# Optimization experiments

Hardware: AMD Instinct MI355X
Metric: run time of the kernel (lower is better)

The kernel has to match this reference:

```python
"""Interleaved hybrid streaming-encoder trunk (4 layers).

Layer i uses token mixer (i mod 2): even layers a chunk-causal gMLP spatial
gating unit, odd layers chunked band attention with a learned clipped
relative-position bias. Each layer is pre-RMSNorm + residual, followed by a
pre-RMSNorm SwiGLU FFN + residual. A final RMSNorm closes the trunk.

Inputs:  x (BATCH, SEQ, D_MODEL) float32 plus per-layer parameters.
Output:  (BATCH, SEQ, D_MODEL) float32.
"""
import jax, jax.numpy as jnp
from jax import lax

D_MODEL = 1024
BATCH = 2
SEQ = 8192
DEPTH = 4

CHUNK = 64
N_MIXERS = 2
EPS = 1e-6

SGU_BLOCK = 128
GMLP_HIDDEN = 2 * D_MODEL
SGU_GROUPS = 8
SGU_GROUP_DIM = GMLP_HIDDEN // SGU_GROUPS

N_HEADS = 16
HEAD_DIM = D_MODEL // N_HEADS
LEFT_CHUNKS = 8
BAND = (LEFT_CHUNKS + 1) * CHUNK
REL_MIN = -(CHUNK - 1)
REL_MAX = 128
N_REL = REL_MAX - REL_MIN + 1

D_FF = -(-(8 * D_MODEL) // (3 * 256)) * 256

N_A = (DEPTH + 1) // 2
N_B = DEPTH // 2


def rms_norm(x, g):
    xf = x.astype(jnp.float32)
    y = xf * lax.rsqrt(jnp.mean(xf * xf, axis=-1, keepdims=True) + EPS)
    return (y * g.astype(jnp.float32)).astype(x.dtype)


def gmlp_mixer(h, w_in, v_gain, w_s, b_s, w_out):
    """u * (W_s v + b) with W_s per channel group, block-causal at CHUNK granularity."""
    bsz, seq, _ = h.shape
    uv = jax.nn.gelu(h @ w_in)
    u, v = jnp.split(uv, 2, axis=-1)
    v = rms_norm(v, v_gain)
    nb = seq // SGU_BLOCK
    v = v.reshape(bsz, nb, SGU_BLOCK, SGU_GROUPS, SGU_GROUP_DIM)
    pos = jnp.arange(SGU_BLOCK)
    mask = (pos[None, :] // CHUNK) <= (pos[:, None] // CHUNK)
    w = w_s * mask.astype(w_s.dtype)[None]
    v = jnp.einsum('gpq,bnqgc->bnpgc', w, v) + b_s.T[None, None, :, :, None]
    y = u * v.reshape(bsz, seq, GMLP_HIDDEN)
    return y @ w_out


def chunk_attention(h, w_qkv, rel_bias, w_out):
    """Each CHUNK of queries attends to its own chunk and LEFT_CHUNKS previous chunks."""
    bsz, seq, _ = h.shape
    nc = seq // CHUNK
    qkv = (h @ w_qkv).reshape(bsz, seq, 3, N_HEADS, HEAD_DIM)
    q, k, v = qkv[:, :, 0], qkv[:, :, 1], qkv[:, :, 2]
    pad = LEFT_CHUNKS * CHUNK
    kp = jnp.pad(k, ((0, 0), (pad, 0), (0, 0), (0, 0)))
    vp = jnp.pad(v, ((0, 0), (pad, 0), (0, 0), (0, 0)))
    qi = jnp.arange(CHUNK)[:, None]
    kj = jnp.arange(BAND)[None, :]
    rel_idx = jnp.clip(qi - (kj - pad), REL_MIN, REL_MAX) - REL_MIN
    bias = rel_bias[:, rel_idx].astype(jnp.float32)
    scale = HEAD_DIM ** -0.5

    def one_chunk(c):
        start = c * CHUNK
        qc = lax.dynamic_slice_in_dim(q, start, CHUNK, axis=1)
        kc = lax.dynamic_slice_in_dim(kp, start, BAND, axis=1)
        vc = lax.dynamic_slice_in_dim(vp, start, BAND, axis=1)
        s = jnp.einsum('bqhd,bkhd->bhqk', qc, kc).astype(jnp.float32) * scale + bias
        valid = kj >= pad - start
        s = jnp.where(valid[None, None], s, -jnp.inf)
        p = jax.nn.softmax(s, axis=-1).astype(vc.dtype)
        return jnp.einsum('bhqk,bkhd->bqhd', p, vc)

    o = lax.map(one_chunk, jnp.arange(nc))
    o = jnp.moveaxis(o, 0, 1).reshape(bsz, seq, N_HEADS * HEAD_DIM)
    return o @ w_out


def swiglu(h, w_gate, w_up, w_down):
    return (jax.nn.silu(h @ w_gate) * (h @ w_up)) @ w_down


def setup_inputs(seed: int = 0) -> dict:
    key = jax.random.key(seed)
    ks = jax.random.split(key, 16)
    f32 = jnp.float32

    def nrm(k, shape, scale):
        return jax.random.normal(k, shape, f32) * scale

    return {
        "x": jax.random.normal(ks[0], (BATCH, SEQ, D_MODEL), f32),
        "norm_mix_g": 1.0 + nrm(ks[1], (DEPTH, D_MODEL), 0.05),
        "norm_ffn_g": 1.0 + nrm(ks[2], (DEPTH, D_MODEL), 0.05),
        "final_g": 1.0 + nrm(ks[3], (D_MODEL,), 0.05),
        "a_w_in": nrm(ks[4], (N_A, D_MODEL, 2 * GMLP_HIDDEN), D_MODEL ** -0.5),
        "a_v_gain": 1.0 + nrm(ks[5], (N_A, GMLP_HIDDEN), 0.05),
        "a_w_s": nrm(ks[6], (N_A, SGU_GROUPS, SGU_BLOCK, SGU_BLOCK), 0.5 * SGU_BLOCK ** -0.5),
        "a_b_s": 1.0 + nrm(ks[7], (N_A, SGU_GROUPS, SGU_BLOCK), 0.1),
        "a_w_out": nrm(ks[8], (N_A, GMLP_HIDDEN, D_MODEL), GMLP_HIDDEN ** -0.5),
        "b_w_qkv": nrm(ks[9], (N_B, D_MODEL, 3 * N_HEADS * HEAD_DIM), D_MODEL ** -0.5),
        "b_rel_bias": nrm(ks[10], (N_B, N_HEADS, N_REL), 0.5),
        "b_w_out": nrm(ks[11], (N_B, N_HEADS * HEAD_DIM, D_MODEL), (N_HEADS * HEAD_DIM) ** -0.5),
        "ffn_w_gate": nrm(ks[12], (DEPTH, D_MODEL, D_FF), D_MODEL ** -0.5),
        "ffn_w_up": nrm(ks[13], (DEPTH, D_MODEL, D_FF), D_MODEL ** -0.5),
        "ffn_w_down": nrm(ks[14], (DEPTH, D_FF, D_MODEL), D_FF ** -0.5),
    }


def reference(x, norm_mix_g, norm_ffn_g, final_g, a_w_in, a_v_gain, a_w_s, a_b_s,
              a_w_out, b_w_qkv, b_rel_bias, b_w_out, ffn_w_gate, ffn_w_up, ffn_w_down):
    for i in range(DEPTH):
        j = i // N_MIXERS
        hn = rms_norm(x, norm_mix_g[i])
        if i % N_MIXERS == 0:
            x = x + gmlp_mixer(hn, a_w_in[j], a_v_gain[j], a_w_s[j], a_b_s[j], a_w_out[j])
        else:
            x = x + chunk_attention(hn, b_w_qkv[j], b_rel_bias[j], b_w_out[j])
        hn = rms_norm(x, norm_ffn_g[i])
        x = x + swiglu(hn, ffn_w_gate[i], ffn_w_up[i], ffn_w_down[i])
    return rms_norm(x, final_g)
```

## Files before the change

kernel.hip:

```cpp
#include <hip/hip_runtime.h>
#include <cstdio>
#include <cstdint>
#ifndef PROBE
#define PROBE 0
#endif
namespace pg8 {
#define PG8_LAS __attribute__((address_space(3)))
typedef unsigned short bf16_t;
typedef short bf16x8 __attribute__((ext_vector_type(8)));
typedef float f32x4 __attribute__((ext_vector_type(4)));
typedef unsigned u32x4 __attribute__((ext_vector_type(4)));
constexpr int BM = 256, BK = 64, HALF = 128, HTB = HALF * BK * 2  , STAGE_BYTES = 8 * HTB, NXCD = 8, WGM = 8;

__host__ __device__ __forceinline__ int lds_byte(int r, int c) { const int st = (r >> 4) * 2 + (c >> 5), rr = r & 15, cc = c & 31, ob = rr * 64 + cc * 2; return st * 1024 + (ob ^ (((ob >> 9) & 1) << 5)); }
__host__ __device__ __forceinline__ void stage_rc(int b, int& R, int& C) { const int st = b / 1024, sb = b % 1024, swz = sb ^ (((sb >> 9) & 1) << 5); R = (st >> 1) * 16 + swz / 64; C = (st & 1) * 32 + (swz % 64) / 2; }
__host__ __device__ __forceinline__ int perm32(int rho) { const int n = rho >> 4, i = rho & 15; return 8 * (i >> 2) + 4 * n + (i & 3); }

struct Unit { int pm, pn, hf; };
struct Gemm { const bf16_t* A; const bf16_t* Bt; int M, N, K, lda; };

struct StaticOrder {
    int nM, nN, nwg, G, c;
    __host__ __device__ void init(int M, int N, int G_, int c_) { nM = M / BM; nN = N / BM; nwg = nM * nN; G = G_; c = c_; }
    __host__ __device__ bool next(int i, Unit& u) const {
// ... 201 lines not shown
        voffA[i] = (unsigned)(R * g.lda + C) * 2u; voffB[i] = (unsigned)(Rb * K + C) * 2u; }
    const size_t kstep = (size_t)(BK * 2);
    const size_t hstep = (size_t)HALF * K * 2;
    const size_t tstep = 2 * hstep; const size_t hstepA = (size_t)HALF * g.lda * 2, tstepA = 2 * hstepA;
    const unsigned ldsw = (unsigned)wid * 1024u;
    const int aoff = lds_byte(wr * 64 + fr, fq * 8), boff = lds_byte(wc * 32 + fr, fq * 8);
#define PG8_SA(b, h) (((b) * 2 + (h)) * HTB)
#define PG8_SB(b, h) ((4 + (b) * 2 + (h)) * HTB)
#define PG8_STAGE(bufoff, gbase, voff) do { _Pragma("unroll") for (int _i = 0; _i < 2; ++_i) \
        __builtin_amdgcn_global_load_lds((const unsigned*)((const char*)(gbase) + (voff)[_i]), (PG8_LAS unsigned*)(lds + (bufoff) + ldsw + _i * 8192), 16, 0, 0); } while (0)
#define PG8_LDA(dst, b, h) do { _Pragma("unroll") for (int m = 0; m < 4; ++m) _Pragma("unroll") for (int k = 0; k < 2; ++k) dst[m][k] = *(const PG8_LAS bf16x8*)(lds + PG8_SA(b, h) + aoff + m * 2048 + k * 1024); } while (0)
#define PG8_LDB(dst, b, h) do { _Pragma("unroll") for (int n = 0; n < 2; ++n) _Pragma("unroll") for (int k = 0; k < 2; ++k) dst[n][k] = *(const PG8_LAS bf16x8*)(lds + PG8_SB(b, h) + boff + n * 2048 + k * 1024); } while (0)
#define PG8_MMA(ai, bj, At, Bt) do { __builtin_amdgcn_s_setprio(1); _Pragma("unroll") for (int m = 0; m < 4; ++m) _Pragma("unroll") for (int n = 0; n < 2; ++n) _Pragma("unroll") for (int k = 0; k < 2; ++k) \
        acc[ai][bj][m][n] = __builtin_amdgcn_mfma_f32_16x16x32_bf16(Bt[n][k], At[m][k], acc[ai][bj][m][n], 0, 0, 0); __builtin_amdgcn_s_setprio(0); } while (0)
#define PG8_WAIT_V(n) asm volatile("s_waitcnt vmcnt(" #n ")" ::: "memory")
#define PG8_WAIT_L(n) asm volatile("s_waitcnt lgkmcnt(" #n ")" ::: "memory")
#define PG8_BAR __builtin_amdgcn_s_barrier()
#define PG8_SCHED __builtin_amdgcn_sched_barrier(0)
    Unit cur, nxt; int ui = 0;
    if (!S.next(0, cur)) return;
    f32x4 acc[2][2][4][2];
#pragma unroll
    for (int a = 0; a < 2; ++a)
#pragma unroll
        for (int b = 0; b < 2; ++b)
#pragma unroll
            for (int m = 0; m < 4; ++m)
#pragma unroll
                for (int n = 0; n < 2; ++n) acc[a][b][m][n] = (f32x4){0.f, 0.f, 0.f, 0.f};
    bf16x8 At[4][2], B0[2][2], B1[2][2];
    const char* cA = (const char*)g.A + (size_t)cur.pm * tstepA; const char* cB = (const char*)g.Bt + (size_t)S.brow(cur) * K * 2;
    S.a_ready(cur);
    if constexpr (SP2) {
        PG8_STAGE(PG8_SB(0, 0), cB, voffB); PG8_STAGE(PG8_SB(0, 1), cB + hstep, voffB); PG8_STAGE(PG8_SA(0, 0), cA, voffA); PG8_STAGE(PG8_SA(0, 1), cA + hstepA, voffA);
        if (wr == 1) PG8_BAR;
        PG8_WAIT_V(2); PG8_BAR;
        PG8_STAGE(PG8_SB(1, 0), cB + kstep, voffB); PG8_STAGE(PG8_SA(1, 0), cA + kstep, voffA); PG8_STAGE(PG8_SB(1, 1), cB + hstep + kstep, voffB);
        PG8_WAIT_V(6); PG8_BAR;
    } else {
        PG8_STAGE(PG8_SB(0, 0), cB, voffB); PG8_STAGE(PG8_SA(0, 0), cA, voffA); PG8_STAGE(PG8_SB(0, 1), cB + hstep, voffB); PG8_STAGE(PG8_SA(0, 1), cA + hstepA, voffA);
        if (wr == 1) PG8_BAR;
        PG8_WAIT_V(4); PG8_BAR;
        PG8_STAGE(PG8_SB(1, 0), cB + kstep, voffB); PG8_STAGE(PG8_SA(1, 0), cA + kstep, voffA); PG8_STAGE(PG8_SB(1, 1), cB + hstep + kstep, voffB);
        PG8_WAIT_V(6); PG8_BAR;
    }
    for (;;) {
        const bool has_next = S.next(ui + 1, nxt);
        const char* nA = has_next ? (const char*)g.A + (size_t)nxt.pm * tstepA : cA; const char* nB = has_next ? (const char*)g.Bt + (size_t)S.brow(nxt) * K * 2 : cB;
        const bool full = !(Sched::HAS_HALF && cur.hf);
        const int ntl = (PROBE == 9 && Epi::PROBE_TWICE) ? 2 * nt : nt;
        for (int t = 0; t < ntl; t += 2) {
            const bool last = (t == ntl - 2);
            const int t1 = (t + 1 >= nt) ? t + 1 - nt : t + 1, t2 = (t + 2 >= nt) ? t + 2 - nt : t + 2;
            const char* a1 = cA + (size_t)t1 * kstep;
            const char* a2 = last ? nA : cA + (size_t)t2 * kstep; const char* b2 = last ? nB : cB + (size_t)t2 * kstep;
            const char* a3 = a2 + kstep; const char* b3 = b2 + kstep;
            if (last && has_next) S.a_ready(nxt);
            if constexpr (SP2) {
            PG8_LDB(B0, 0, 0); if (full) PG8_LDB(B1, 0, 1); PG8_SCHED; PG8_LDA(At, 0, 0); PG8_STAGE(PG8_SA(1, 1), a1 + hstepA, voffA);
            PG8_WAIT_V(8); PG8_WAIT_L(0); PG8_BAR; PG8_MMA(0, 0, At, B0); if (full) PG8_MMA(0, 1, At, B1); PG8_BAR; PG8_SCHED;
            PG8_LDA(At, 0, 1); PG8_STAGE(PG8_SB(0, 0), b2, voffB); PG8_STAGE(PG8_SB(0, 1), b2 + hstep, voffB); PG8_STAGE(PG8_SA(0, 0), a2, voffA);
            PG8_WAIT_V(8); PG8_WAIT_L(0); PG8_BAR; PG8_MMA(1, 0, At, B0); if (full) PG8_MMA(1, 1, At, B1); PG8_BAR; PG8_SCHED;
            PG8_LDB(B0, 1, 0); if (full) PG8_LDB(B1, 1, 1); PG8_SCHED; PG8_LDA(At, 1, 0); PG8_STAGE(PG8_SA(0, 1), a2 + hstepA, voffA);
            PG8_WAIT_V(8); PG8_WAIT_L(0); PG8_BAR; PG8_MMA(0, 0, At, B0); if (full) PG8_MMA(0, 1, At, B1); PG8_BAR; PG8_SCHED;
            PG8_LDA(At, 1, 1); PG8_STAGE(PG8_SB(1, 0), b3, voffB); PG8_STAGE(PG8_SB(1, 1), b3 + hstep, voffB); PG8_STAGE(PG8_SA(1, 0), a3, voffA);
            PG8_WAIT_V(8); PG8_WAIT_L(0); PG8_BAR; PG8_MMA(1, 0, At, B0); if (full) PG8_MMA(1, 1, At, B1); PG8_BAR; PG8_SCHED;
            } else {
            PG8_LDB(B0, 0, 0); PG8_SCHED; PG8_LDA(At, 0, 0); PG8_STAGE(PG8_SA(1, 1), a1 + hstepA, voffA);
            PG8_WAIT_L(8); PG8_BAR; PG8_WAIT_L(0); PG8_MMA(0, 0, At, B0); PG8_BAR; PG8_SCHED;
            PG8_LDB(B1, 0, 1); PG8_STAGE(PG8_SB(0, 0), b2, voffB);
            PG8_BAR; PG8_WAIT_L(0); if (full) PG8_MMA(0, 1, At, B1); PG8_BAR;
            PG8_LDA(At, 0, 1); PG8_STAGE(PG8_SA(0, 0), a2, voffA);
            PG8_BAR; PG8_WAIT_L(0); PG8_MMA(1, 0, At, B0); PG8_BAR; PG8_SCHED;
            PG8_STAGE(PG8_SB(0, 1), b2 + hstep, voffB);
            PG8_WAIT_V(6); PG8_BAR; if (full) PG8_MMA(1, 1, At, B1); PG8_BAR;
            PG8_LDB(B0, 1, 0); PG8_SCHED; PG8_LDA(At, 1, 0); PG8_STAGE(PG8_SA(0, 1), a2 + hstepA, voffA);
            PG8_WAIT_L(8); PG8_BAR; PG8_WAIT_L(0); PG8_MMA(0, 0, At, B0); PG8_BAR; PG8_SCHED;
            PG8_LDB(B1, 1, 1); PG8_STAGE(PG8_SB(1, 0), b3, voffB);
            PG8_BAR; PG8_WAIT_L(0); if (full) PG8_MMA(0, 1, At, B1); PG8_BAR;
            PG8_LDA(At, 1, 1); PG8_STAGE(PG8_SA(1, 0), a3, voffA);
            PG8_BAR; PG8_WAIT_L(0); PG8_MMA(1, 0, At, B0); PG8_BAR; PG8_SCHED;
            PG8_STAGE(PG8_SB(1, 1), b3 + hstep, voffB);
            PG8_WAIT_V(6); PG8_BAR; if (full) PG8_MMA(1, 1, At, B1); PG8_BAR;
            }
        }
        if constexpr (ALIGN_EPI) { if (wr == 0) PG8_BAR; }
        if constexpr (!Epi::AFTER_DRAIN) { E(acc, cur, wr, wc, fr, fq); if (PROBE == 8 && Epi::PROBE_TWICE) { asm volatile("" ::: "memory"); E(acc, cur, wr, wc, fr, fq); } S.done(cur); }
        if (!has_next) break;
#pragma unroll
        for (int a = 0; a < 2; ++a)
#pragma unroll
            for (int b = 0; b < 2; ++b)
#pragma unroll
                for (int m = 0; m < 4; ++m)
#pragma unroll
                    for (int n = 0; n < 2; ++n) acc[a][b][m][n] = (f32x4){0.f, 0.f, 0.f, 0.f};
        cur = nxt; cA = nA; cB = nB; ++ui;
        if constexpr (ALIGN_EPI) { if (wr == 1) PG8_BAR; }
    }
    PG8_WAIT_V(0);
    if constexpr (!ALIGN_EPI) { if (wr == 0) PG8_BAR; }
    PG8_BAR;
    if constexpr (Epi::AFTER_DRAIN) { E.fused(acc, cur, wr, wc, fr, fq, lds, wid, lane); S.done(cur); }
#undef PG8_SA
#undef PG8_SB
#undef PG8_STAGE
#undef PG8_LDA
#undef PG8_LDB
#undef PG8_MMA
#undef PG8_WAIT_V
#undef PG8_WAIT_L
#undef PG8_BAR
#undef PG8_SCHED
}
}

constexpr int NWAVES = 8;
constexpr int BATCH = 2, SEQ = 8192, D = 1024, DEPTH = 4, M = BATCH * SEQ;
constexpr int GH = 2048, GH2 = 4096, SGU_G = 8, SGU_P = 128, SGU_C = 256;
constexpr int NH = 16, HD = 64, NREL = 192, CHUNK = 64;
constexpr int FF = 2816, FF2 = 5632, FF_NFULL = 20;
constexpr float EPS = 1e-6f;
constexpr float LOG2E = 1.4426950408889634f;
constexpr float QSCALE = 0.125f * LOG2E;

#ifndef MK_PER_PHASE
#define MK_PER_PHASE 0
#endif
constexpr int N_PHASES = 22;

constexpr size_t MiB = 1u << 20;
constexpr size_t WS_CTL = 0, CTL_ZERO_BYTES = 64 * 1024;
constexpr size_t WS_XSS = 1 * MiB;
constexpr size_t WS_VSS = 2 * MiB;
constexpr size_t WS_W = 4 * MiB;
constexpr size_t WS_XB = 110 * MiB;
constexpr size_t WS_ACT = 142 * MiB;
constexpr size_t WS_END = 270 * MiB;
constexpr size_t WO_IN = 0, WO_AOUT = 8388608, WO_QKV = 12582912, WO_BOUT = 18874368, WO_GU = 20971520, WO_DN = 44040192, WO_END = 55574528;
static_assert(WS_W + WO_END * 2 <= WS_XB && WS_XB + (size_t)M * D * 2 <= WS_ACT && WS_ACT + (size_t)M * GH2 * 2 <= WS_END, "d_ws map");
constexpr int CW_BAR = 1024;

constexpr int RING_OFF = 0, RING_BYTES = 131072;
constexpr int LDSCTL_OFF = RING_BYTES, MISC_OFF = LDSCTL_OFF + 320, RSTAB_OFF = LDSCTL_OFF + 1024;
constexpr int LDS_BYTES = 147456;
static_assert(MISC_OFF + 128 <= LDS_BYTES, "LDS map");

#define GAS __attribute__((address_space(1)))
#define LAS __attribute__((address_space(3)))
typedef unsigned short bf16;
typedef unsigned v4u __attribute__((ext_vector_type(4)));
typedef unsigned v2u __attribute__((ext_vector_type(2)));
typedef float f32x4 __attribute__((ext_vector_type(4)));
typedef float f32x16 __attribute__((ext_vector_type(16)));
typedef short bf16x8 __attribute__((ext_vector_type(8)));
typedef short s16x4 __attribute__((ext_vector_type(4)));
typedef GAS unsigned gu32;
#define RLX_AGENT __ATOMIC_RELAXED, __HIP_MEMORY_SCOPE_AGENT
#define LDS_WAIT() asm volatile("s_waitcnt lgkmcnt(0)" ::: "memory")
#define VM_WAIT() asm volatile("s_waitcnt vmcnt(0)" ::: "memory")
__device__ __forceinline__ unsigned pk2(float lo, float hi) { return pg8::cvt_pk_bf16(lo, hi); }
__device__ __forceinline__ float bf_lo(unsigned w) { return __uint_as_float(w << 16); }
__device__ __forceinline__ float bf_hi(unsigned w) { return __uint_as_float(w & 0xffff0000u); }
__device__ __forceinline__ float wave_sum(float v) {
#pragma unroll
    for (int o = 1; o < 64; o <<= 1) v += __shfl_xor(v, o);
    return v;
}
#define XB_TMO      128
#define XB_XCNT(j)  (256  + 64 * (j))
#define XB_XSUB(j)  (1280 + 64 * (j))
#define XB_XGEN(j)  (2304 + 64 * (j))
#define XB_TOP      3328
#define XB_TOPGEN   3392
#define XCD_BAR_WORDS 3456
#define XB_SPIN_CAP (1u << 18)

__device__ __forceinline__ unsigned xb_ld(unsigned* p)              { return __hip_atomic_load(p, __ATOMIC_RELAXED, __HIP_MEMORY_SCOPE_AGENT); }
__device__ __forceinline__ unsigned xb_add(unsigned* p, unsigned v) { return __hip_atomic_fetch_add(p, v, __ATOMIC_RELAXED, __HIP_MEMORY_SCOPE_AGENT); }
__device__ __forceinline__ unsigned xb_xcc_id() { return (unsigned)__builtin_amdgcn_s_getreg((3 << 11) | 20) & 0xFu; }
#define XB_SPIN(cond, bar) do { unsigned _sp = 0; while (cond) { __builtin_amdgcn_s_sleep(1); \
    if ((++_sp & 255u) == 0u) { if (xb_ld(&(bar)[XB_TMO])) break; if (_sp > XB_SPIN_CAP) { atomicAdd(&(bar)[XB_TMO], 1u); break; } } } } while (0)

struct XcdBarrier {
    unsigned* bar; unsigned x;
    volatile LAS unsigned* st;
};

__device__ __forceinline__ XcdBarrier xcd_barrier_post(unsigned* bar, volatile LAS unsigned* st) {
    XcdBarrier b; b.bar = bar; b.x = xb_xcc_id(); b.st = st;
    if (threadIdx.x == 0) (void)xb_add(&bar[XB_XCNT(b.x)], 1u);
    return b;
}
__device__ __forceinline__ void xcd_barrier_complete(unsigned* bar, unsigned x, unsigned& nloc, unsigned& nx) {
    const unsigned G = gridDim.x * gridDim.y * gridDim.z;
    unsigned sum, cnt, mine, sp = 0u;
    for (;;) {
        sum = 0u; cnt = 0u; mine = 0u;
#pragma unroll
        for (unsigned j = 0; j < 16; ++j) { const unsigned c = xb_ld(&bar[XB_XCNT(j)]); sum += c; cnt += (c > 0u) ? 1u : 0u; mine = (j == x) ? c : mine; }
        if (sum == G) break;
        __builtin_amdgcn_s_sleep(1);
        if ((++sp & 255u) == 0u) { if (xb_ld(&bar[XB_TMO])) break; if (sp > XB_SPIN_CAP) { atomicAdd(&bar[XB_TMO], 1u); break; } }
    }
    nloc = mine > 0u ? mine : 1u; nx = cnt > 0u ? cnt : 1u;
}

__device__ __forceinline__ void xcd_barrier(const XcdBarrier& b) {
    asm volatile("s_waitcnt vmcnt(0)" ::: "memory");
    __syncthreads();
    if (threadIdx.x == 0) {
        const unsigned bx_ = xb_xcc_id();
        unsigned* bar = b.bar; asm volatile("" : "+s"(bar));
        __builtin_amdgcn_s_waitcnt(0);
        unsigned nloc = b.st[0], nx = b.st[1];
        if (nloc == 0u) { xcd_barrier_complete(bar, bx_, nloc, nx); b.st[0] = nloc; b.st[1] = nx; }
        const unsigned old = xb_add(&bar[XB_XSUB(bx_)], 1u);
        const unsigned gen = old / nloc;
        if (old + 1u == (gen + 1u) * nloc) {
            __builtin_amdgcn_fence(__ATOMIC_RELEASE, "agent");
            asm volatile("s_waitcnt vmcnt(0)" ::: "memory");
            const unsigned og = xb_add(&bar[XB_TOP], 1u);
            const unsigned tg = og / nx;
            if (og + 1u == (tg + 1u) * nx) xb_add(&bar[XB_TOPGEN], 1u);
            else XB_SPIN(xb_ld(&bar[XB_TOPGEN]) == tg, bar);
            __builtin_amdgcn_fence(__ATOMIC_ACQUIRE, "agent");
            xb_add(&bar[XB_XGEN(bx_)], 1u);
            asm volatile("s_waitcnt vmcnt(0)" ::: "memory");
        } else {
            XB_SPIN(xb_ld(&bar[XB_XGEN(bx_)]) == gen, bar);
            __builtin_amdgcn_fence(__ATOMIC_ACQUIRE, "agent");
            asm volatile("s_waitcnt vmcnt(0)" ::: "memory");
        }
    }
    __syncthreads();
}

__device__ __forceinline__ void p0_transpose_item(const float* W, const float* gain, int K, int N, bf16* WT, int drow0, bool sp, int k0, int n0, LAS unsigned* scr, int lane) {
    const int kp = lane >> 4, n4 = lane & 15;
    f32x4 w[8][2];
    const float* src = W + (size_t)(k0 + 2 * kp) * N + n0 + 4 * n4;
#pragma unroll
    for (int i = 0; i < 8; ++i) { w[i][0] = *(const f32x4*)(src + (size_t)(8 * i) * N); w[i][1] = *(const f32x4*)(src + (size_t)(8 * i + 1) * N); }
    if (gain) {
#pragma unroll
        for (int i = 0; i < 8; ++i) { const float g0 = gain[k0 + 8 * i + 2 * kp], g1 = gain[k0 + 8 * i + 2 * kp + 1]; w[i][0] = w[i][0] * g0; w[i][1] = w[i][1] * g1; }
    }
#pragma unroll
    for (int i = 0; i < 8; ++i)
#pragma unroll
        for (int e = 0; e < 4; ++e) scr[(4 * n4 + e) * 33 + 4 * i + kp] = pk2(w[i][0][e], w[i][1][e]);
    LDS_WAIT(); asm volatile("" ::: "memory");
    const int c = lane & 7;
#pragma unroll
    for (int jn = 0; jn < 8; ++jn) { const int n = (lane >> 3) + 8 * jn; const LAS unsigned* s = scr + n * 33 + 4 * c;
        v4u o; o.x = s[0]; o.y = s[1]; o.z = s[2]; o.w = s[3];
        const int dr = sp ? ((n >> 4) * 32 + ((n & 15) >> 2) * 8 + (n & 3)) : n;
        pg8::store16(WT + (size_t)(drow0 + dr) * K + k0 + 8 * c, o); }
    LDS_WAIT(); asm volatile("" ::: "memory");
}
struct Ptrs {
    const float *x, *norm_mix_g, *norm_ffn_g, *final_g, *a_w_in, *a_v_gain, *a_w_s, *a_b_s, *a_w_out, *b_w_qkv, *b_rel_bias, *b_w_out, *ffn_w_gate, *ffn_w_up, *ffn_w_down;
    float* out; bf16* wt; bf16* xb; bf16* act; float* xss; float* vss;
};
__device__ __forceinline__ void p0_prologue(const Ptrs& P, LAS unsigned char* lds, int vcu, int G, int wave, int lane) {
    LAS unsigned* scr = (LAS unsigned*)(lds + RING_OFF + wave * 16384);
    const int gw = vcu * NWAVES + wave, NGW = G * NWAVES;
    constexpr int I_IN = 16 * 64, I_AOUT = 32 * 16, I_QKV = 16 * 48, I_BOUT = 16 * 16, I_GU = 16 * 44, I_DN = 44 * 16;
    constexpr int NITEMS = 2 * I_IN + 2 * I_AOUT + 2 * I_QKV + 2 * I_BOUT + 8 * I_GU + 4 * I_DN;
    for (int it = gw; it < NITEMS; it += NGW) {
        int r = it; const float* W; const float* gain = nullptr; bf16* dst; int K, N, mode = 0;
        if (r < 2 * I_IN) { const int j = r / I_IN; r -= j * I_IN; W = P.a_w_in + (size_t)j * D * GH2; gain = P.norm_mix_g + (2 * j) * D; K = D; N = GH2; dst = P.wt + WO_IN + (size_t)j * D * GH2; }
        else if ((r -= 2 * I_IN) < 2 * I_AOUT) { const int j = r / I_AOUT; r -= j * I_AOUT; W = P.a_w_out + (size_t)j * GH * D; K = GH; N = D; dst = P.wt + WO_AOUT + (size_t)j * GH * D; }
        else if ((r -= 2 * I_AOUT) < 2 * I_QKV) { const int j = r / I_QKV; r -= j * I_QKV; W = P.b_w_qkv + (size_t)j * D * 3 * D; gain = P.norm_mix_g + (2 * j + 1) * D; K = D; N = 3 * D; dst = P.wt + WO_QKV + (size_t)j * D * 3 * D; }
        else if ((r -= 2 * I_QKV) < 2 * I_BOUT) { const int j = r / I_BOUT; r -= j * I_BOUT; W = P.b_w_out + (size_t)j * D * D; K = D; N = D; dst = P.wt + WO_BOUT + (size_t)j * D * D; }
        else if ((r -= 2 * I_BOUT) < 4 * I_GU) { const int i = r / I_GU; r -= i * I_GU; W = P.ffn_w_gate + (size_t)i * D * FF; gain = P.norm_ffn_g + i * D; K = D; N = FF; dst = P.wt + WO_GU + (size_t)i * D * FF2; mode = 1; }
        else if ((r -= 4 * I_GU) < 4 * I_GU) { const int i = r / I_GU; r -= i * I_GU; W = P.ffn_w_up + (size_t)i * D * FF; gain = P.norm_ffn_g + i * D; K = D; N = FF; dst = P.wt + WO_GU + (size_t)i * D * FF2; mode = 2; }
        else { r -= 4 * I_GU; const int i = r / I_DN; r -= i * I_DN; W = P.ffn_w_down + (size_t)i * FF * D; K = FF; N = D; dst = P.wt + WO_DN + (size_t)i * FF * D; }
        const int nblk = N / 64, kb = r / nblk, nb = r % nblk, k0 = 64 * kb, n0 = 64 * nb;
        const bool sp = (mode != 0) && (n0 >= FF_NFULL * 128);
        const int drow0 = (mode == 0) ? n0 : sp ? (FF_NFULL * 256 + ((n0 - FF_NFULL * 128) >> 6) * 128 + (mode == 2 ? 4 : 0)) : ((n0 >> 7) * 256 + (n0 & 127) + (mode == 2 ? 128 : 0));
        p0_transpose_item(W, gain, K, N, dst, drow0, sp, k0, n0, scr, lane);
    }
    for (int m = gw; m < M; m += 2 * NGW) {
        const int m2 = (m + NGW < M) ? m + NGW : m;
        const GAS f32x4* xr = (const GAS f32x4*)(P.x + (size_t)m * D) + lane; const GAS f32x4* xr2 = (const GAS f32x4*)(P.x + (size_t)m2 * D) + lane; f32x4 v[4], v2[4]; float s = 0.f, s2 = 0.f;
#pragma unroll
        for (int j = 0; j < 4; ++j) { v[j] = xr[64 * j]; v2[j] = xr2[64 * j]; }
#pragma unroll
        for (int j = 0; j < 4; ++j) { s += (v[j].x * v[j].x + v[j].y * v[j].y) + (v[j].z * v[j].z + v[j].w * v[j].w); s2 += (v2[j].x * v2[j].x + v2[j].y * v2[j].y) + (v2[j].z * v2[j].z + v2[j].w * v2[j].w); }
        s = wave_sum(s); s2 = wave_sum(s2);
        GAS unsigned long long* o8 = (GAS unsigned long long*)(P.xb + (size_t)m * D) + lane; GAS unsigned long long* o82 = (GAS unsigned long long*)(P.xb + (size_t)m2 * D) + lane;
#pragma unroll
        for (int j = 0; j < 4; ++j) { o8[64 * j] = (unsigned long long)pk2(v[j].x, v[j].y) | ((unsigned long long)pk2(v[j].z, v[j].w) << 32);
            o82[64 * j] = (unsigned long long)pk2(v2[j].x, v2[j].y) | ((unsigned long long)pk2(v2[j].z, v2[j].w) << 32); }
        if (lane < pg8::NSLOT_X) { P.xss[(size_t)m * pg8::NSLOT_X + lane] = (lane == 0) ? s : 0.f; P.xss[(size_t)m2 * pg8::NSLOT_X + lane] = (lane == 0) ? s2 : 0.f; }
    }
}

constexpr int SP_A_PITCH = 272, SP_V_PITCH = 528;
constexpr int SP_A_OFF = 0, SP_V_OFF = 36864, SP_R_OFF = 106496;
typedef short v4i16_t __attribute__((ext_vector_type(4)));
__device__ __forceinline__ s16x4 tr_read(const LAS unsigned char* p) { return __builtin_bit_cast(s16x4, __builtin_amdgcn_ds_read_tr16_b64_v4i16((LAS v4i16_t*)p)); }
template <bool DRY> __device__ __forceinline__ void spatial_phase(const Ptrs& P, int j, LAS unsigned char* lds, int vcu, int G, int tid, int wave, int lane) {
    asm volatile("" : "+v"(tid), "+v"(lane));
    bf16* uv = P.act;
    LAS unsigned char* Aimg = lds + SP_A_OFF; LAS unsigned char* Vimg = lds + SP_V_OFF; LAS float* rsL = (LAS float*)(lds + SP_R_OFF);
    const int fr = lane & 15, fq = lane >> 4;
    for (int unit = vcu; unit < (M / SGU_P) * SGU_G; unit += G) {
        const int nb = unit >> 3, g = unit & 7, row0 = nb * SGU_P;
        if (tid < SGU_P) { const f32x4* p = (const f32x4*)(P.vss + (size_t)(row0 + tid) * pg8::NSLOT_V); float s = 0.f;
#pragma unroll
            for (int k = 0; k < 8; ++k) { const f32x4 v = p[k]; s += (v[0] + v[1]) + (v[2] + v[3]); }
            rsL[tid] = __builtin_amdgcn_rsqf(s * (1.0f / GH) + EPS); }
        { v4u t[8];
#pragma unroll
            for (int i = 0; i < 8; ++i) { const int pc = tid + 512 * i, q = pc >> 5, ch = pc & 31; t[i] = *(const v4u*)(uv + (size_t)(row0 + q) * GH2 + GH + g * SGU_C + ch * 8); }
#pragma unroll
            for (int i = 0; i < 8; ++i) { const int pc = tid + 512 * i, q = pc >> 5, ch = pc & 31; *(LAS v4u*)(Vimg + q * SP_V_PITCH + ch * 16) = t[i]; } }
        __syncthreads();
        { const float* ws = P.a_w_s + ((size_t)j * SGU_G + g) * SGU_P * SGU_P;
#pragma unroll
            for (int i = 0; i < 4; ++i) { const int e = tid + 512 * i, p = e >> 4, q0 = (e & 15) * 8;
                const f32x4 w0 = *(const f32x4*)(ws + p * SGU_P + q0), w1 = *(const f32x4*)(ws + p * SGU_P + q0 + 4);
                const f32x4 r0 = *(const LAS f32x4*)(rsL + q0), r1 = *(const LAS f32x4*)(rsL + q0 + 4);
                v4u o; o.x = pk2(w0[0] * r0[0], w0[1] * r0[1]); o.y = pk2(w0[2] * r0[2], w0[3] * r0[3]); o.z = pk2(w1[0] * r1[0], w1[1] * r1[1]); o.w = pk2(w1[2] * r1[2], w1[3] * r1[3]);
                *(LAS v4u*)(Aimg + p * SP_A_PITCH + q0 * 2) = o; } }
        __syncthreads();
        bf16x8 vf[2][4];
        { const LAS unsigned char* vb = Vimg + (8 * fq + ((lane & 15) >> 2)) * SP_V_PITCH + (32 * wave + 8 * (lane & 3)) * 2;
#pragma unroll
            for (int ks = 0; ks < 4; ++ks)
#pragma unroll
                for (int n = 0; n < 2; ++n) { const s16x4 lo = tr_read(vb + ks * 32 * SP_V_PITCH + n * 8), hi = tr_read(vb + ks * 32 * SP_V_PITCH + 4 * SP_V_PITCH + n * 8);
                    vf[n][ks] = (bf16x8){lo[0], lo[1], lo[2], lo[3], hi[0], hi[1], hi[2], hi[3]}; } }
        const int cc = g * SGU_C + 32 * wave + 8 * fq;
        const f32x4 gn0 = *(const f32x4*)(P.a_v_gain + (size_t)j * GH + cc), gn1 = *(const f32x4*)(P.a_v_gain + (size_t)j * GH + cc + 4);
#pragma unroll
        for (int pt = 0; pt < 8; ++pt) {
            f32x4 a0 = {0.f, 0.f, 0.f, 0.f}, a1 = {0.f, 0.f, 0.f, 0.f};
            const LAS unsigned char* ab = Aimg + (16 * pt + fr) * SP_A_PITCH + (8 * fq) * 2;
#pragma unroll
            for (int ks = 0; ks < 4; ++ks) if (ks < (pt < 4 ? 2 : 4)) { const bf16x8 af = *(const LAS bf16x8*)(ab + ks * 64);
                a0 = __builtin_amdgcn_mfma_f32_16x16x32_bf16(vf[0][ks], af, a0, 0, 0, 0); a1 = __builtin_amdgcn_mfma_f32_16x16x32_bf16(vf[1][ks], af, a1, 0, 0, 0); }
            const int p = 16 * pt + fr; bf16* up = uv + (size_t)(row0 + p) * GH2 + cc;
            const float b = P.a_b_s[((size_t)j * SGU_G + g) * SGU_P + p];
            const v4u u8 = *(const v4u*)up;
            v4u o;
            o.x = pk2(bf_lo(u8.x) * (gn0[0] * a0[0] + b), bf_hi(u8.x) * (gn0[1] * a0[1] + b)); o.y = pk2(bf_lo(u8.y) * (gn0[2] * a0[2] + b), bf_hi(u8.y) * (gn0[3] * a0[3] + b));
            o.z = pk2(bf_lo(u8.z) * (gn1[0] * a1[0] + b), bf_hi(u8.z) * (gn1[1] * a1[1] + b)); o.w = pk2(bf_lo(u8.w) * (gn1[2] * a1[2] + b), bf_hi(u8.w) * (gn1[3] * a1[3] + b));
            if (DRY) *(v4u*)(P.xb + (size_t)(row0 + p) * D + (g & 3) * SGU_C + 32 * wave + 8 * fq) = o; else pg8::store16(up, o);
        }
        __syncthreads();
    }
}

constexpr int AT_K = 0, AT_V = 16384, AT_BT = 32768, AT_WS = 33792, AT_OST = 36864;
constexpr float ATT_THR = 8.0f;
__device__ __forceinline__ int crow(int r, int hi) { return (r & 3) + 8 * (r >> 2) + 4 * hi; }
#define MX3(a, b, c) __builtin_fmaxf(__builtin_fmaxf((a), (b)), (c))
template <bool DRY> __device__ __forceinline__ void attn_phase(const Ptrs& P, int j, LAS unsigned char* lds, int vcu, int G, int tid, int wave, int lane) {
    asm volatile("" : "+v"(tid), "+v"(lane));
    bf16* Q = P.act; const bf16* Kt = P.act + (size_t)M * D; const bf16* Vt = P.act + (size_t)2 * M * D;
    const int r32 = lane & 31, hi = lane >> 5, ci = wave >> 1, qh = wave & 1;
    LAS float* bt = (LAS float*)(lds + AT_BT); LAS float* wsf = (LAS float*)(lds + AT_WS) + wave * 64;
    for (int unit = vcu; unit < BATCH * NH * (SEQ / 256); unit += G) {
        const int bh = unit >> 5, cq = unit & 31, b = bh >> 4, h = bh & 15;
        const size_t rowbase = (size_t)b * SEQ;
        if (tid < NREL) bt[tid] = P.b_rel_bias[((size_t)j * NH + h) * NREL + tid] * LOG2E;
        const size_t qrow = rowbase + (size_t)(4 * cq + ci) * CHUNK + 32 * qh;
        const int s_lo = (4 * cq >= 8) ? 0 : 8 - 4 * cq;
        const long trow0 = (long)rowbase + (long)(4 * cq - 8) * CHUNK;
        const bf16* ksrc = Kt + (trow0 + lane) * D + h * HD + wave * 8;
        const bf16* vsrc = Vt + (trow0 + 16 * (wave & 3) + (lane >> 2)) * D + h * HD + (wave >> 2) * 32 + (lane & 3) * 8;
#define ATT_DMA(t) do { const int sl_ = ((t) & 1) * 8192; \
            __builtin_amdgcn_global_load_lds((const unsigned*)(ksrc + (long)(t) * CHUNK * D), (LAS unsigned*)(lds + AT_K + sl_ + wave * 1024), 16, 0, 0); \
            __builtin_amdgcn_global_load_lds((const unsigned*)(vsrc + (long)(t) * CHUNK * D), (LAS unsigned*)(lds + AT_V + sl_ + wave * 1024), 16, 0, 0); } while (0)
        ATT_DMA(s_lo);
        bf16x8 qr[4];
#pragma unroll
        for (int d0 = 0; d0 < 4; ++d0) qr[d0] = *(const bf16x8*)(Q + (qrow + r32) * D + h * HD + d0 * 16 + hi * 8);
        float mhat = 0.f, lrun = 0.f; f32x16 o0 = {}, o1 = {};
        const int s_first = (ci > s_lo) ? ci : s_lo;
        for (int s = s_lo; s < 12; ++s) {
            asm volatile("s_waitcnt vmcnt(0)" ::: "memory");
            __syncthreads();
            if (s + 1 < 12) ATT_DMA(s + 1);
            const int delta = ci + 8 - s;
            if (delta >= 0 && delta <= 8) {
                const LAS unsigned char* Ks = lds + AT_K + (s & 1) * 8192; const LAS unsigned char* Vs = lds + AT_V + (s & 1) * 8192;
                f32x16 p0, p1;
                { const float c0 = ((delta >= 3) ? bt[NREL - 1] : 0.f) - mhat;
#pragma unroll
                    for (int r = 0; r < 16; ++r) { p0[r] = c0; p1[r] = c0; } }
                { const LAS unsigned char* kb = Ks + hi * 1024 + r32 * 16;
#pragma unroll
                    for (int d0 = 0; d0 < 4; ++d0) { const bf16x8 k0 = *(const LAS bf16x8*)(kb + d0 * 2048), k1 = *(const LAS bf16x8*)(kb + d0 * 2048 + 512);
                        p0 = __builtin_amdgcn_mfma_f32_32x32x16_bf16(k0, qr[d0], p0, 0, 0, 0); p1 = __builtin_amdgcn_mfma_f32_32x32x16_bf16(k1, qr[d0], p1, 0, 0, 0); } }
                if (delta < 3) {
                    const int base = 64 * delta + 32 * qh + r32 + 63;
#pragma unroll
                    for (int r = 0; r < 16; ++r) { const int k0 = crow(r, hi); int i0 = base - k0, i1 = base - k0 - 32; i0 = i0 > NREL - 1 ? NREL - 1 : i0; i1 = i1 > NREL - 1 ? NREL - 1 : i1; i0 = i0 < 0 ? 0 : i0; i1 = i1 < 0 ? 0 : i1;
                        p0[r] += bt[i0]; p1[r] += bt[i1]; }
                }
                float rm;
                { float a = MX3(p0[0], p0[1], p1[0]), c = MX3(p0[2], p0[3], p1[1]); a = MX3(a, p1[2], p1[3]);
#pragma unroll
                    for (int r = 4; r < 16; r += 4) { a = MX3(a, p0[r], p0[r + 1]); c = MX3(c, p0[r + 2], p0[r + 3]); a = MX3(a, p1[r], p1[r + 1]); c = MX3(c, p1[r + 2], p1[r + 3]); }
                    rm = __builtin_fmaxf(a, c);
                    auto rr = __builtin_amdgcn_permlane32_swap(__float_as_uint(rm), __float_as_uint(rm), false, false); rm = __builtin_fmaxf(__uint_as_float(rr[0]), __uint_as_float(rr[1])); }
                if (s == s_first) {
                    mhat = rm;
#pragma unroll
                    for (int r = 0; r < 16; ++r) { p0[r] -= rm; p1[r] -= rm; }
                } else if (__any(rm > ATT_THR)) {
                    const float dl = __builtin_fmaxf(rm, 0.f); mhat += dl;
#pragma unroll
                    for (int r = 0; r < 16; ++r) { p0[r] -= dl; p1[r] -= dl; }
                    const float f = __builtin_amdgcn_exp2f(-dl); lrun *= f;
                    if (hi == 0) wsf[r32] = f;
#pragma unroll
                    for (int r = 0; r < 16; ++r) { const float fr_ = wsf[crow(r, hi)]; o0[r] *= fr_; o1[r] *= fr_; }
                }
                float psum = 0.f;
#pragma unroll
                for (int r = 0; r < 16; ++r) { p0[r] = __builtin_amdgcn_exp2f(p0[r]); p1[r] = __builtin_amdgcn_exp2f(p1[r]); psum += p0[r] + p1[r]; }
                lrun += psum;
                v4u pw[4];
                pw[0] = (v4u){pk2(p0[0], p0[1]), pk2(p0[2], p0[3]), pk2(p0[4], p0[5]), pk2(p0[6], p0[7])};
                pw[1] = (v4u){pk2(p0[8], p0[9]), pk2(p0[10], p0[11]), pk2(p0[12], p0[13]), pk2(p0[14], p0[15])};
                pw[2] = (v4u){pk2(p1[0], p1[1]), pk2(p1[2], p1[3]), pk2(p1[4], p1[5]), pk2(p1[6], p1[7])};
                pw[3] = (v4u){pk2(p1[8], p1[9]), pk2(p1[10], p1[11]), pk2(p1[12], p1[13]), pk2(p1[14], p1[15])};
                const LAS unsigned char* vb = Vs + ((lane >> 4) & 1) * 32 + (lane & 3) * 8 + (4 * hi + ((lane & 15) >> 2)) * 64;
#pragma unroll
                for (int ks = 0; ks < 4; ++ks) { const bf16x8 pa = __builtin_bit_cast(bf16x8, pw[ks]);
                    { const s16x4 lo = tr_read(vb + ks * 1024), hh = tr_read(vb + ks * 1024 + 512); const bf16x8 vfr = (bf16x8){lo[0], lo[1], lo[2], lo[3], hh[0], hh[1], hh[2], hh[3]};
                        o0 = __builtin_amdgcn_mfma_f32_32x32x16_bf16(pa, vfr, o0, 0, 0, 0); }
                    { const s16x4 lo = tr_read(vb + 4096 + ks * 1024), hh = tr_read(vb + 4096 + ks * 1024 + 512); const bf16x8 vfr = (bf16x8){lo[0], lo[1], lo[2], lo[3], hh[0], hh[1], hh[2], hh[3]};
                        o1 = __builtin_amdgcn_mfma_f32_32x32x16_bf16(pa, vfr, o1, 0, 0, 0); } }
            }
        }
#undef ATT_DMA
        { auto rr = __builtin_amdgcn_permlane32_swap(__float_as_uint(lrun), __float_as_uint(lrun), false, false); lrun = __uint_as_float(rr[0]) + __uint_as_float(rr[1]); }
        if (hi == 0) wsf[32 + r32] = lrun;
        { LAS bf16* stg = (LAS bf16*)(lds + AT_OST) + wave * 2048;
#pragma unroll
            for (int r = 0; r < 16; ++r) { const int orow = crow(r, hi); const float rl = __builtin_amdgcn_rcpf(wsf[32 + orow]);
                stg[orow * 64 + r32] = (bf16)(pk2(o0[r] * rl, 0.f) & 0xffffu); stg[orow * 64 + 32 + r32] = (bf16)(pk2(o1[r] * rl, 0.f) & 0xffffu); }
            bf16* Ow = (DRY ? P.xb : Q) + qrow * D + h * HD;
#pragma unroll
            for (int i = 0; i < 4; ++i) { const int row = i * 8 + (lane >> 3), ch = lane & 7; const v4u v = *(const LAS v4u*)(stg + row * 64 + ch * 8); *(v4u*)(Ow + (size_t)row * D + ch * 8) = v; } }
        __syncthreads();
    }
}
#undef MX3

__device__ __forceinline__ void final_phase(const Ptrs& P, int vcu, int G, int wave, int lane) {
    asm volatile("" : "+v"(lane));
    const int gw = vcu * NWAVES + wave, NGW = G * NWAVES;
    f32x4 gn[4];
#pragma unroll
    for (int j = 0; j < 4; ++j) gn[j] = ((const f32x4*)P.final_g)[lane + 64 * j];
    for (int m = gw; m < M; m += NGW) {
        const f32x4 sv = *(const f32x4*)(P.xss + (size_t)m * pg8::NSLOT_X + (lane & 3) * 4);
        float s = (sv[0] + sv[1]) + (sv[2] + sv[3]); s += __shfl_xor(s, 1); s += __shfl_xor(s, 2);
        const float r = __builtin_amdgcn_rsqf(s * (1.0f / D) + EPS);
        const GAS v2u* xr = (const GAS v2u*)(P.xb + (size_t)m * D) + lane;
        GAS f32x4* orow = (GAS f32x4*)(P.out + (size_t)m * D) + lane;
#pragma unroll
        for (int j = 0; j < 4; ++j) { const v2u w = xr[64 * j]; const f32x4 v = {bf_lo(w.x), bf_hi(w.x), bf_lo(w.y), bf_hi(w.y)}; orow[64 * j] = v * r * gn[j]; }
    }
}

__device__ __forceinline__ int launder_s(int x) { asm volatile("" : "+s"(x)); return x; }
struct Args { const float* in[15]; float* out; unsigned char* ws; int ph_lo, ph_hi; };
static_assert(sizeof(Args) == 17 * 8 + 8, "Args has no padding");
__global__ void __launch_bounds__(NWAVES * 64, 2) trunk_fwd(Args args) {
    extern __shared__ __attribute__((aligned(16))) unsigned char lds_raw[];
    LAS unsigned char* lds = (LAS unsigned char*)lds_raw;
    volatile LAS unsigned* MISC = (volatile LAS unsigned*)(lds + MISC_OFF);
    const int tid = threadIdx.x, lane = tid & 63, wave = __builtin_amdgcn_readfirstlane(tid >> 6);
    const int G = gridDim.x; const int bx = blockIdx.x; const int vcu = (G % 8 == 0) ? (bx % 8) * (G / 8) + bx / 8 : bx;
    unsigned char* ws = args.ws;
    gu32* ctl = (gu32*)(ws + WS_CTL);
    Ptrs P;
    P.x = args.in[0]; P.norm_mix_g = args.in[1]; P.norm_ffn_g = args.in[2]; P.final_g = args.in[3]; P.a_w_in = args.in[4]; P.a_v_gain = args.in[5]; P.a_w_s = args.in[6]; P.a_b_s = args.in[7];
    P.a_w_out = args.in[8]; P.b_w_qkv = args.in[9]; P.b_rel_bias = args.in[10]; P.b_w_out = args.in[11]; P.ffn_w_gate = args.in[12]; P.ffn_w_up = args.in[13]; P.ffn_w_down = args.in[14];
    P.out = args.out; P.wt = (bf16*)(ws + WS_W); P.xb = (bf16*)(ws + WS_XB); P.act = (bf16*)(ws + WS_ACT); P.xss = (float*)(ws + WS_XSS); P.vss = (float*)(ws + WS_VSS);
    for (int u = tid; u < (LDS_BYTES - LDSCTL_OFF) / 4; u += NWAVES * 64) ((LAS unsigned*)(lds + LDSCTL_OFF))[u] = 0u;
    __syncthreads();
    XcdBarrier bar; bar.bar = (unsigned*)(ctl + CW_BAR); bar.x = 0; bar.st = nullptr;
    if (!MK_PER_PHASE) bar = xcd_barrier_post((unsigned*)(ctl + CW_BAR), MISC + 8);
    const int lo = args.ph_lo, hi = args.ph_hi;
#define RS_TABLE(S) pg8::RsTab rt{(const LAS float*)(lds + RSTAB_OFF), -1}; { pg8::Unit u0_; if (S.next(0, u0_)) { rt.pm = u0_.pm; pg8::build_rs_table(P.xss, u0_.pm, (LAS float*)(lds + RSTAB_OFF), tid, 1.0f / D, EPS); } }
#ifndef DBG_MASK
#define DBG_MASK 0xff
#endif
#if MK_PER_PHASE
#define IN(k) (lo <= (k) && (k) < hi)
#else
#define IN(k) true
#endif
#define SEAM(k) do { if (IN(k) && IN((k) + 1)) { xcd_barrier(bar); if (PROBE == 1) xcd_barrier(bar); } } while (0)

    if ((DBG_MASK & 1) && IN(0)) { p0_prologue(P, lds, vcu, G, wave, lane); if (PROBE == 2) { __syncthreads(); p0_prologue(P, lds, vcu, G, wave, lane); } }
    SEAM(0);
#pragma unroll 1
    for (int layer = 0; layer < DEPTH; ++layer) {
        const int j = layer >> 1, ph = 1 + 5 * layer;
        const bf16* wgu = P.wt + WO_GU + (size_t)layer * D * FF2; const bf16* wdn = P.wt + WO_DN + (size_t)layer * FF * D;
        if ((layer & 1) == 0) {
            if ((DBG_MASK & 2) && IN(ph)) { pg8::Gemm g{P.xb, P.wt + WO_IN + (size_t)j * D * GH2, M, GH2, D, D}; pg8::StaticOrder S; S.init(M, GH2, G, launder_s(bx));
                RS_TABLE(S);
                pg8::EpiGeluStats E{P.act, GH2, P.xss, P.vss, GH / 256, EPS, rt};
                pg8::gemm_phase<pg8::EpiGeluStats, pg8::StaticOrder, true, true>(lds + RING_OFF, g, S, E);
                if (PROBE == 5) { __syncthreads(); pg8::gemm_phase<pg8::EpiGeluStats, pg8::StaticOrder, true, true>(lds + RING_OFF, g, S, E); } }
            SEAM(ph);
            if ((DBG_MASK & 4) && IN(ph + 1)) { if (PROBE == 4) spatial_phase<true>(P, j, lds, vcu, G, tid, wave, lane); spatial_phase<false>(P, j, lds, vcu, G, tid, wave, lane); }
            SEAM(ph + 1);
            if ((DBG_MASK & 8) && IN(ph + 2)) { pg8::Gemm g{P.act, P.wt + WO_AOUT + (size_t)j * GH * D, M, D, GH, GH2}; pg8::StaticOrder S; S.init(M, D, G, launder_s(bx));
                pg8::EpiResid E{P.xb, P.xss, D};
                pg8::gemm_phase<pg8::EpiResid, pg8::StaticOrder, false, true>(lds + RING_OFF, g, S, E); }
            SEAM(ph + 2);
        } else {
            if ((DBG_MASK & 16) && IN(ph)) { pg8::Gemm g{P.xb, P.wt + WO_QKV + (size_t)j * D * 3 * D, M, 3 * D, D, D}; pg8::StaticOrder S; S.init(M, 3 * D, G, launder_s(bx));
                RS_TABLE(S);
                pg8::EpiQkv E{P.act, D, (size_t)M * D, P.xss, EPS, QSCALE, rt};
                pg8::gemm_phase<pg8::EpiQkv, pg8::StaticOrder, true, true>(lds + RING_OFF, g, S, E);
                if (PROBE == 7) { __syncthreads(); pg8::gemm_phase<pg8::EpiQkv, pg8::StaticOrder, true, true>(lds + RING_OFF, g, S, E); } }
            SEAM(ph);
            if ((DBG_MASK & 32) && IN(ph + 1)) { if (PROBE == 3) attn_phase<true>(P, j, lds, vcu, G, tid, wave, lane); attn_phase<false>(P, j, lds, vcu, G, tid, wave, lane); }
            SEAM(ph + 1);
            if ((DBG_MASK & 8) && IN(ph + 2)) { pg8::Gemm g{P.act, P.wt + WO_BOUT + (size_t)j * D * D, M, D, D, D}; pg8::StaticOrder S; S.init(M, D, G, launder_s(bx));
                pg8::EpiResid E{P.xb, P.xss, D};
                pg8::gemm_phase<pg8::EpiResid, pg8::StaticOrder, false, true>(lds + RING_OFF, g, S, E); }
            SEAM(ph + 2);
        }
        if ((DBG_MASK & 64) && IN(ph + 3)) { pg8::Gemm g{P.xb, wgu, M, FF2, D, D}; pg8::FfnOrder S; S.init(M, FF_NFULL, G, launder_s(bx));
            RS_TABLE(S);
            pg8::EpiSwiglu E{P.act, FF, P.xss, EPS, rt, FF_NFULL * 128};
            pg8::gemm_phase<pg8::EpiSwiglu, pg8::FfnOrder, true, true>(lds + RING_OFF, g, S, E); }
        SEAM(ph + 3);
        if ((DBG_MASK & 8) && IN(ph + 4)) { pg8::Gemm g{P.act, wdn, M, D, FF, FF}; pg8::StaticOrder S; S.init(M, D, G, launder_s(bx));
            pg8::EpiResid E{P.xb, P.xss, D};
            pg8::gemm_phase<pg8::EpiResid, pg8::StaticOrder, false, true>(lds + RING_OFF, g, S, E); }
        SEAM(ph + 4);
    }
    if ((DBG_MASK & 128) && IN(N_PHASES - 1)) final_phase(P, vcu, G, wave, lane);
#undef IN
#undef SEAM
}

extern "C" void kernel_launch(void* const* d_in, const int* in_sizes, int n_in, void* d_out, int out_size, void* d_ws, size_t ws_size, hipStream_t stream) {
    static int grid = 0;
    if (grid == 0) {
        if (n_in != 15 || in_sizes[0] != M * D || out_size != M * D || ws_size < WS_END) { fprintf(stderr, "kernel_launch: unexpected shapes (n_in %d, in0 %d, out %d, ws %zu < %zu); nothing launched\n", n_in, n_in > 0 ? in_sizes[0] : -1, out_size, ws_size, (size_t)WS_END); grid = -1; return; }
        int dev = 0, cus = 0, per_cu = 0;
        if (hipGetDevice(&dev) != hipSuccess || hipDeviceGetAttribute(&cus, hipDeviceAttributeMultiprocessorCount, dev) != hipSuccess) { grid = -1; return; }
        if (hipFuncSetAttribute((const void*)trunk_fwd, hipFuncAttributeMaxDynamicSharedMemorySize, LDS_BYTES) != hipSuccess) { fprintf(stderr, "kernel_launch: hipFuncSetAttribute failed\n"); grid = -1; return; }
        if (hipOccupancyMaxActiveBlocksPerMultiprocessor(&per_cu, (const void*)trunk_fwd, NWAVES * 64, LDS_BYTES) != hipSuccess || per_cu < 1) { fprintf(stderr, "kernel_launch: occupancy query reports %d workgroups per CU; nothing launched\n", per_cu); (void)hipGetLastError(); grid = -1; return; }
        grid = cus;
    }
    if (grid < 0) return;
    if (hipMemsetAsync((char*)d_ws + WS_CTL, 0, CTL_ZERO_BYTES, stream) != hipSuccess) return;
    Args a{};
    for (int i = 0; i < 15; ++i) a.in[i] = (const float*)d_in[i];
    a.out = (float*)d_out; a.ws = (unsigned char*)d_ws;
#if MK_PER_PHASE
    for (int p = 0; p < N_PHASES; ++p) { a.ph_lo = p; a.ph_hi = p + 1; hipLaunchKernelGGL(trunk_fwd, dim3(grid), dim3(NWAVES * 64), LDS_BYTES, stream, a); }
#else
    a.ph_lo = 0; a.ph_hi = N_PHASES;
    hipLaunchKernelGGL(trunk_fwd, dim3(grid), dim3(NWAVES * 64), LDS_BYTES, stream, a);
#endif
}
```

Baseline: 1.978 ms.

## Deepen attention K/V prefetch ring to six slots with per-wave chunk loop

The band-attention phase now keeps a six-slot LDS ring for K/V tiles and prefetches four chunks ahead instead of double buffering one ahead. Each wave loops over only its nine relevant key chunks rather than scanning all twelve and skipping. The relative bias table is pre-shifted by its last entry so the per-tile constant offset disappears. Thread/lane ids are rederived from threadIdx inside the phases. This uses much more LDS and adds a barrier before the output staging reuses the K region, which may lower occupancy or add sync cost.

Result: no change. 1.967 ms (-0.6%).

```diff
diff --git a/kernel.hip b/kernel.hip
--- a/kernel.hip
+++ b/kernel.hip
@@ -527,8 +527,8 @@
 constexpr int SP_A_OFF = 0, SP_V_OFF = 36864, SP_R_OFF = 106496;
 typedef short v4i16_t __attribute__((ext_vector_type(4)));
 __device__ __forceinline__ s16x4 tr_read(const LAS unsigned char* p) { return __builtin_bit_cast(s16x4, __builtin_amdgcn_ds_read_tr16_b64_v4i16((LAS v4i16_t*)p)); }
-template <bool DRY> __device__ __forceinline__ void spatial_phase(const Ptrs& P, int j, LAS unsigned char* lds, int vcu, int G, int tid, int wave, int lane) {
-    asm volatile("" : "+v"(tid), "+v"(lane));
+template <bool DRY> __device__ __forceinline__ void spatial_phase(const Ptrs& P, int j, LAS unsigned char* lds, int vcu, int G, int wave) {
+    int tid = threadIdx.x; asm volatile("" : "+v"(tid)); const int lane = tid & 63;
     bf16* uv = P.act;
     LAS unsigned char* Aimg = lds + SP_A_OFF; LAS unsigned char* Vimg = lds + SP_V_OFF; LAS float* rsL = (LAS float*)(lds + SP_R_OFF);
     const int fr = lane & 15, fq = lane >> 4;
@@ -580,42 +580,45 @@
     }
 }
 
-constexpr int AT_K = 0, AT_V = 16384, AT_BT = 32768, AT_WS = 33792, AT_OST = 36864;
+constexpr int AT_NSL = 6, AT_K = 0, AT_V = AT_NSL * 8192, AT_BT = 2 * AT_NSL * 8192, AT_WS = AT_BT + 1024, AT_OST = AT_K;
 constexpr float ATT_THR = 8.0f;
 __device__ __forceinline__ int crow(int r, int hi) { return (r & 3) + 8 * (r >> 2) + 4 * hi; }
 #define MX3(a, b, c) __builtin_fmaxf(__builtin_fmaxf((a), (b)), (c))
-template <bool DRY> __device__ __forceinline__ void attn_phase(const Ptrs& P, int j, LAS unsigned char* lds, int vcu, int G, int tid, int wave, int lane) {
-    asm volatile("" : "+v"(tid), "+v"(lane));
+template <bool DRY> __device__ __forceinline__ void attn_phase(const Ptrs& P, int j, LAS unsigned char* lds, int vcu, int G, int wave) {
+    int tid = threadIdx.x; asm volatile("" : "+v"(tid)); const int lane = tid & 63;
     bf16* Q = P.act; const bf16* Kt = P.act + (size_t)M * D; const bf16* Vt = P.act + (size_t)2 * M * D;
     const int r32 = lane & 31, hi = lane >> 5, ci = wave >> 1, qh = wave & 1;
     LAS float* bt = (LAS float*)(lds + AT_BT); LAS float* wsf = (LAS float*)(lds + AT_WS) + wave * 64;
     for (int unit = vcu; unit < BATCH * NH * (SEQ / 256); unit += G) {
         const int bh = unit >> 5, cq = unit & 31, b = bh >> 4, h = bh & 15;
         const size_t rowbase = (size_t)b * SEQ;
-        if (tid < NREL) bt[tid] = P.b_rel_bias[((size_t)j * NH + h) * NREL + tid] * LOG2E;
+        if (tid < NREL) { const float* rb = P.b_rel_bias + ((size_t)j * NH + h) * NREL; bt[tid] = (rb[tid] - rb[NREL - 1]) * LOG2E; }
         const size_t qrow = rowbase + (size_t)(4 * cq + ci) * CHUNK + 32 * qh;
         const int s_lo = (4 * cq >= 8) ? 0 : 8 - 4 * cq;
         const long trow0 = (long)rowbase + (long)(4 * cq - 8) * CHUNK;
         const bf16* ksrc = Kt + (trow0 + lane) * D + h * HD + wave * 8;
         const bf16* vsrc = Vt + (trow0 + 16 * (wave & 3) + (lane >> 2)) * D + h * HD + (wave >> 2) * 32 + (lane & 3) * 8;
-#define ATT_DMA(t) do { const int sl_ = ((t) & 1) * 8192; \
+#define ATT_DMA(t) do { const int sl_ = ((t) % AT_NSL) * 8192; \
             __builtin_amdgcn_global_load_lds((const unsigned*)(ksrc + (long)(t) * CHUNK * D), (LAS unsigned*)(lds + AT_K + sl_ + wave * 1024), 16, 0, 0); \
             __builtin_amdgcn_global_load_lds((const unsigned*)(vsrc + (long)(t) * CHUNK * D), (LAS unsigned*)(lds + AT_V + sl_ + wave * 1024), 16, 0, 0); } while (0)
-        ATT_DMA(s_lo);
+#pragma unroll
+        for (int t = 0; t < 4; ++t) if (t >= s_lo) ATT_DMA(t);
         bf16x8 qr[4];
 #pragma unroll
         for (int d0 = 0; d0 < 4; ++d0) qr[d0] = *(const bf16x8*)(Q + (qrow + r32) * D + h * HD + d0 * 16 + hi * 8);
         float mhat = 0.f, lrun = 0.f; f32x16 o0 = {}, o1 = {};
-        const int s_first = (ci > s_lo) ? ci : s_lo;
-        for (int s = s_lo; s < 12; ++s) {
+        const int j_first = (s_lo > ci) ? s_lo - ci : 0;
+#pragma unroll 1
+        for (int jj = 0; jj < 9; ++jj) {
+            const int s = ci + jj;
             asm volatile("s_waitcnt vmcnt(0)" ::: "memory");
             __syncthreads();
-            if (s + 1 < 12) ATT_DMA(s + 1);
-            const int delta = ci + 8 - s;
-            if (delta >= 0 && delta <= 8) {
-                const LAS unsigned char* Ks = lds + AT_K + (s & 1) * 8192; const LAS unsigned char* Vs = lds + AT_V + (s & 1) * 8192;
+            if (jj + 4 < 12 && jj + 4 >= s_lo) ATT_DMA(jj + 4);
+            const int delta = 8 - jj;
+            if (jj >= j_first) {
+                const LAS unsigned char* Ks = lds + AT_K + (s % AT_NSL) * 8192; const LAS unsigned char* Vs = lds + AT_V + (s % AT_NSL) * 8192;
                 f32x16 p0, p1;
-                { const float c0 = ((delta >= 3) ? bt[NREL - 1] : 0.f) - mhat;
+                { const float c0 = -mhat;
 #pragma unroll
                     for (int r = 0; r < 16; ++r) { p0[r] = c0; p1[r] = c0; } }
                 { const LAS unsigned char* kb = Ks + hi * 1024 + r32 * 16;
@@ -634,7 +637,7 @@
                     for (int r = 4; r < 16; r += 4) { a = MX3(a, p0[r], p0[r + 1]); c = MX3(c, p0[r + 2], p0[r + 3]); a = MX3(a, p1[r], p1[r + 1]); c = MX3(c, p1[r + 2], p1[r + 3]); }
                     rm = __builtin_fmaxf(a, c);
                     auto rr = __builtin_amdgcn_permlane32_swap(__float_as_uint(rm), __float_as_uint(rm), false, false); rm = __builtin_fmaxf(__uint_as_float(rr[0]), __uint_as_float(rr[1])); }
-                if (s == s_first) {
+                if (jj == j_first) {
                     mhat = rm;
 #pragma unroll
                     for (int r = 0; r < 16; ++r) { p0[r] -= rm; p1[r] -= rm; }
@@ -666,6 +669,7 @@
             }
         }
 #undef ATT_DMA
+        __syncthreads();
         { auto rr = __builtin_amdgcn_permlane32_swap(__float_as_uint(lrun), __float_as_uint(lrun), false, false); lrun = __uint_as_float(rr[0]) + __uint_as_float(rr[1]); }
         if (hi == 0) wsf[32 + r32] = lrun;
         { LAS bf16* stg = (LAS bf16*)(lds + AT_OST) + wave * 2048;
@@ -680,8 +684,8 @@
 }
 #undef MX3
 
-__device__ __forceinline__ void final_phase(const Ptrs& P, int vcu, int G, int wave, int lane) {
-    asm volatile("" : "+v"(lane));
+__device__ __forceinline__ void final_phase(const Ptrs& P, int vcu, int G, int wave) {
+    int tid_ = threadIdx.x; asm volatile("" : "+v"(tid_)); const int lane = tid_ & 63;
     const int gw = vcu * NWAVES + wave, NGW = G * NWAVES;
     f32x4 gn[4];
 #pragma unroll
@@ -741,7 +745,7 @@
                 pg8::gemm_phase<pg8::EpiGeluStats, pg8::StaticOrder, true, true>(lds + RING_OFF, g, S, E);
                 if (PROBE == 5) { __syncthreads(); pg8::gemm_phase<pg8::EpiGeluStats, pg8::StaticOrder, true, true>(lds + RING_OFF, g, S, E); } }
             SEAM(ph);
-            if ((DBG_MASK & 4) && IN(ph + 1)) { if (PROBE == 4) spatial_phase<true>(P, j, lds, vcu, G, tid, wave, lane); spatial_phase<false>(P, j, lds, vcu, G, tid, wave, lane); }
+            if ((DBG_MASK & 4) && IN(ph + 1)) { if (PROBE == 4) spatial_phase<true>(P, j, lds, vcu, G, wave); spatial_phase<false>(P, j, lds, vcu, G, wave); }
             SEAM(ph + 1);
             if ((DBG_MASK & 8) && IN(ph + 2)) { pg8::Gemm g{P.act, P.wt + WO_AOUT + (size_t)j * GH * D, M, D, GH, GH2}; pg8::StaticOrder S; S.init(M, D, G, launder_s(bx));
                 pg8::EpiResid E{P.xb, P.xss, D};
@@ -754,7 +758,7 @@
                 pg8::gemm_phase<pg8::EpiQkv, pg8::StaticOrder, true, true>(lds + RING_OFF, g, S, E);
                 if (PROBE == 7) { __syncthreads(); pg8::gemm_phase<pg8::EpiQkv, pg8::StaticOrder, true, true>(lds + RING_OFF, g, S, E); } }
             SEAM(ph);
-            if ((DBG_MASK & 32) && IN(ph + 1)) { if (PROBE == 3) attn_phase<true>(P, j, lds, vcu, G, tid, wave, lane); attn_phase<false>(P, j, lds, vcu, G, tid, wave, lane); }
+            if ((DBG_MASK & 32) && IN(ph + 1)) { if (PROBE == 3) attn_phase<true>(P, j, lds, vcu, G, wave); attn_phase<false>(P, j, lds, vcu, G, wave); }
             SEAM(ph + 1);
             if ((DBG_MASK & 8) && IN(ph + 2)) { pg8::Gemm g{P.act, P.wt + WO_BOUT + (size_t)j * D * D, M, D, D, D}; pg8::StaticOrder S; S.init(M, D, G, launder_s(bx));
                 pg8::EpiResid E{P.xb, P.xss, D};
@@ -771,7 +775,7 @@
             pg8::gemm_phase<pg8::EpiResid, pg8::StaticOrder, false, true>(lds + RING_OFF, g, S, E); }
         SEAM(ph + 4);
     }
-    if ((DBG_MASK & 128) && IN(N_PHASES - 1)) final_phase(P, vcu, G, wave, lane);
+    if ((DBG_MASK & 128) && IN(N_PHASES - 1)) final_phase(P, vcu, G, wave);
 #undef IN
 #undef SEAM
 }
```
